# Performance work log

Measured on AMD Instinct MI355X. Metric: run time of the kernel, lower is better.

Reference implementation:

```python
import math
import jax, jax.numpy as jnp
from jax import lax

D_MODEL = 1024
BATCH = 16
SEQ = 256
DEPTH = 4
DEC_BATCH = 8
DEC_SEQ = 1024
PAST_LEN = 512

GRID_W = 64
D_BRANCH = D_MODEL // 2
S5_GROUP = 16
S5_GROUPS = D_BRANCH // S5_GROUP
S5_STATE = 64
N_DIR = 2
DH = 64
N_HEADS = D_BRANCH // (2 * DH)
DV = 2 * DH
POOL_WINDOWS = (2, 4, 8, 16)
POOL_GROUP = D_BRANCH // len(POOL_WINDOWS)
D_FF = ((8 * D_MODEL // 3 + 255) // 256) * 256
N_MOD = 9
N_BRANCH = 3
IN_W = 5 * D_BRANCH + N_BRANCH * D_MODEL
SPLITS = [D_BRANCH, 2 * D_BRANCH, 3 * D_BRANCH, 4 * D_BRANCH, 5 * D_BRANCH]
ROPE_BASE = 10000.0
EPS = 1e-6
Q_BLOCK = 128
DENSE_MAX_KEYS = 2048


def rmsnorm(x, g):
    xf = x.astype(jnp.float32)
    y = xf * lax.rsqrt(jnp.mean(xf * xf, axis=-1, keepdims=True) + EPS)
    return (y * g.astype(jnp.float32)).astype(x.dtype)


def swiglu(h, w_in, w_out):
    a, b = jnp.split(h @ w_in, 2, axis=-1)
    return (jax.nn.silu(a) * b) @ w_out


def adaln(cvec, w_mod, b_mod):
    m = jax.nn.silu(cvec) @ w_mod + b_mod
    return m.reshape(cvec.shape[0], 1, N_MOD, D_MODEL)


def axial_rope_tables(L):
    rows = L // GRID_W
    row = jnp.repeat(jnp.arange(rows, dtype=jnp.float32), GRID_W)
    col = jnp.tile(jnp.arange(GRID_W, dtype=jnp.float32), rows)
    n_freq = DH // 4
    inv = ROPE_BASE ** (-jnp.arange(n_freq, dtype=jnp.float32) / n_freq)
    ar = row[:, None] * inv
    ac = col[:, None] * inv
    return jnp.cos(ar), jnp.sin(ar), jnp.cos(ac), jnp.sin(ac)


def apply_rope(x, tabs):
    cr, sr, cc, sc = [t[None, :, None, None, :].astype(x.dtype) for t in tabs]

    def rot(y, cs, sn):
        y1, y2 = jnp.split(y, 2, axis=-1)
        return jnp.concatenate([y1 * cs - y2 * sn, y2 * cs + y1 * sn], axis=-1)

    xr, xc = jnp.split(x, 2, axis=-1)
    return jnp.concatenate([rot(xr, cr, sr), rot(xc, cc, sc)], axis=-1)


def cmul(ar, ai, br, bi):
    return ar * br - ai * bi, ar * bi + ai * br


def scan_combine(e1, e2):
    a1r, a1i, b1r, b1i = e1
    a2r, a2i, b2r, b2i = e2
    ar, ai = cmul(a2r, a2i, a1r, a1i)
    br, bi = cmul(a2r, a2i, b1r, b1i)
    return ar, ai, br + b2r, bi + b2i


def s5_mixer(u, lam_re, lam_im, log_dt, b_re, b_im, c_re, c_im, d_skip, w_glu, h0):
    f32 = jnp.float32
    bsz, L, _ = u.shape
    uf = u.astype(f32).reshape(bsz, L, S5_GROUPS, S5_GROUP)
    y = uf * d_skip.astype(f32).reshape(S5_GROUPS, S5_GROUP)
    finals = []
    for d in range(N_DIR):
        lr = lam_re[d].astype(f32)
        li = lam_im[d].astype(f32)
        dt = jnp.exp(log_dt[d].astype(f32))[:, None]
        mag = jnp.exp(lr * dt)
        abr = mag * jnp.cos(li * dt)
        abi = mag * jnp.sin(li * dt)
        den = lr * lr + li * li
        nr = abr - 1.0
        kr = (nr * lr + abi * li) / den
        ki = (abi * lr - nr * li) / den
        br = b_re[d].astype(f32)
        bi = b_im[d].astype(f32)
        bbr = kr[..., None] * br - ki[..., None] * bi
        bbi = kr[..., None] * bi + ki[..., None] * br
        xr = jnp.einsum('blgc,gpc->blgp', uf, bbr)
        xi = jnp.einsum('blgc,gpc->blgp', uf, bbi)
        ar = jnp.broadcast_to(abr, xr.shape)
        ai = jnp.broadcast_to(abi, xi.shape)
        cum_r, cum_i, hr, hi = lax.associative_scan(scan_combine, (ar, ai, xr, xi), axis=1, reverse=(d == 1))
        if h0 is None:
            end = L - 1 if d == 0 else 0
            finals.append(jnp.stack([hr[:, end], hi[:, end]], axis=1))
        else:
            h0r = h0[:, d, 0].astype(f32)[:, None]
            h0i = h0[:, d, 1].astype(f32)[:, None]
            hr = hr + cum_r * h0r - cum_i * h0i
            hi = hi + cum_r * h0i + cum_i * h0r
        y = y + jnp.einsum('gcp,blgp->blgc', c_re[d].astype(f32), hr) - jnp.einsum('gcp,blgp->blgc', c_im[d].astype(f32), hi)
    y = jax.nn.gelu(y.reshape(bsz, L, D_BRANCH)).astype(u.dtype)
    y = y * jax.nn.sigmoid(y @ w_glu)
    final = jnp.stack(finals, axis=1).astype(u.dtype) if h0 is None else None
    return y, final


def diff_attention(q, keys, vals, lam, lam_init, g):
    bsz, Lq = q.shape[0], q.shape[1]
    scale = DH ** -0.5

    def attend(qb):
        s = jnp.einsum('bqhmd,bkhmd->bhmqk', qb, keys).astype(jnp.float32) * scale
        p = jax.nn.softmax(s, axis=-1)
        a = (p[:, :, 0] - lam * p[:, :, 1]).astype(vals.dtype)
        return jnp.einsum('bhqk,bkhe->bqhe', a, vals)

    if keys.shape[1] >= DENSE_MAX_KEYS:
        nb = Lq // Q_BLOCK
        qb = jnp.moveaxis(q.reshape(bsz, nb, Q_BLOCK, N_HEADS, 2, DH), 1, 0)
        o = lax.map(attend, qb)
        o = jnp.moveaxis(o, 0, 1).reshape(bsz, Lq, N_HEADS, DV)
    else:
        o = attend(q)
    o = rmsnorm(o, g) * (1.0 - lam_init)
    return o.reshape(bsz, Lq, N_HEADS * DV)


def pool_mixer(z, w_pool, scale):
    bsz, L, _ = z.shape
    zf = z.astype(jnp.float32).reshape(bsz, L, len(POOL_WINDOWS), POOL_GROUP)
    cs = jnp.concatenate([jnp.zeros_like(zf[:, :1]), jnp.cumsum(zf, axis=1)], axis=1)
    t = jnp.arange(L)
    outs = []
    for gi, w in enumerate(POOL_WINDOWS):
        lo = jnp.clip(t - w // 2, 0, L)
        hi = jnp.clip(t - w // 2 + w, 0, L)
        csg = cs[:, :, gi]
        mean = (csg[:, hi] - csg[:, lo]) / (hi - lo).astype(jnp.float32)[None, :, None]
        outs.append(mean - zf[:, :, gi])
    pooled = jnp.stack(outs, axis=2).astype(z.dtype)
    y = jnp.einsum('blgc,gcd->blgd', pooled, w_pool).reshape(bsz, L, D_BRANCH)
    return y * scale


def token_mixer(h, lp, layer_idx, ctx):
    bsz, L, _ = h.shape
    u, q, k, v, z, g = jnp.split(h @ lp['w_in'], SPLITS, axis=-1)
    q = q.reshape(bsz, L, N_HEADS, 2, DH)
    k = k.reshape(bsz, L, N_HEADS, 2, DH)
    v = v.reshape(bsz, L, N_HEADS, DV)
    f32 = jnp.float32
    lam_init = 0.8 - 0.6 * math.exp(-0.3 * layer_idx)
    lam = (jnp.exp(jnp.sum(lp['lam_q1'].astype(f32) * lp['lam_k1'].astype(f32)))
           - jnp.exp(jnp.sum(lp['lam_q2'].astype(f32) * lp['lam_k2'].astype(f32))) + lam_init)
    s5_args = (lp['lam_re'], lp['lam_im'], lp['log_dt'], lp['b_re'], lp['b_im'], lp['c_re'], lp['c_im'], lp['d_skip'], lp['w_glu'])
    if ctx is None:
        ya, s_fin = s5_mixer(u, *s5_args, None)
        yb = diff_attention(q, k, v, lam, lam_init, lp['attn_norm_g'])
        new = (k, v, s_fin)
    else:
        k_ctx, v_ctx, s_ctx = ctx
        tabs = axial_rope_tables(L)
        q = apply_rope(q, tabs)
        k = apply_rope(k, tabs)
        ya, _ = s5_mixer(u, *s5_args, s_ctx)
        yb = diff_attention(q, jnp.concatenate([k, k_ctx], axis=1), jnp.concatenate([v, v_ctx], axis=1),
                            lam, lam_init, lp['attn_norm_g'])
        new = None
    yc = pool_mixer(z, lp['w_pool'], lp['pool_scale'])
    ys = jnp.stack([ya, yb, yc], axis=2)
    gates = jax.nn.sigmoid(g.reshape(bsz, L, N_BRANCH, D_MODEL))
    merged = jnp.sum(gates * jnp.einsum('blnc,ncd->blnd', ys, lp['w_branch']), axis=2)
    return merged @ lp['w_out'], new


def trunk_layer(x, mod, lp, layer_idx, ctx):
    ng = lp['norm_g']
    n = rmsnorm(x, ng[0]) * (1.0 + mod[..., 1, :]) + mod[..., 0, :]
    x = x + 0.5 * mod[..., 2, :] * swiglu(n, lp['w_ffn_in'][0], lp['w_ffn_out'][0])
    n = rmsnorm(x, ng[1]) * (1.0 + mod[..., 4, :]) + mod[..., 3, :]
    y, new = token_mixer(n, lp, layer_idx, ctx)
    x = x + mod[..., 5, :] * y
    n = rmsnorm(x, ng[2]) * (1.0 + mod[..., 7, :]) + mod[..., 6, :]
    x = x + 0.5 * mod[..., 8, :] * swiglu(n, lp['w_ffn_in'][1], lp['w_ffn_out'][1])
    return x, new


def setup_inputs(seed: int = 0) -> dict:
    key = jax.random.key(seed)
    keys = list(jax.random.split(key, 40))
    f32 = jnp.float32

    def nrm(shape, s):
        return jax.random.normal(keys.pop(), shape, f32) * s

    G, P = S5_GROUPS, S5_STATE
    return {
        'x_prompt': nrm((BATCH, SEQ, D_MODEL), 1.0),
        'x_sample': nrm((DEC_BATCH, DEC_SEQ, D_MODEL), 1.0),
        'cache_k': nrm((DEC_BATCH, DEPTH, PAST_LEN, N_HEADS, 2, DH), 1.0),
        'cache_v': nrm((DEC_BATCH, DEPTH, PAST_LEN, N_HEADS, DV), 1.0),
        'state_ssm': nrm((DEC_BATCH, DEPTH, N_DIR, 2, G, P), 0.3),
        'c': nrm((DEC_BATCH, D_MODEL), 1.0),
        'c_ctx': nrm((D_MODEL,), 1.0),
        'norm_g': 1.0 + nrm((DEPTH, 3, D_MODEL), 0.02),
        'w_mod': nrm((DEPTH, D_MODEL, N_MOD * D_MODEL), 0.3 * D_MODEL ** -0.5),
        'b_mod': nrm((DEPTH, N_MOD * D_MODEL), 0.02),
        'w_ffn_in': nrm((DEPTH, 2, D_MODEL, 2 * D_FF), D_MODEL ** -0.5),
        'w_ffn_out': nrm((DEPTH, 2, D_FF, D_MODEL), D_FF ** -0.5),
        'w_in': nrm((DEPTH, D_MODEL, IN_W), D_MODEL ** -0.5),
        'ssm_lam_re': -0.5 + nrm((DEPTH, N_DIR, G, P), 0.01),
        'ssm_lam_im': jnp.pi * jnp.arange(P, dtype=f32) + nrm((DEPTH, N_DIR, G, P), 0.01),
        'ssm_log_dt': jax.random.uniform(keys.pop(), (DEPTH, N_DIR, G), f32, math.log(1e-3), math.log(1e-1)),
        'ssm_b_re': nrm((DEPTH, N_DIR, G, P, S5_GROUP), (2 * S5_GROUP) ** -0.5),
        'ssm_b_im': nrm((DEPTH, N_DIR, G, P, S5_GROUP), (2 * S5_GROUP) ** -0.5),
        'ssm_c_re': nrm((DEPTH, N_DIR, G, S5_GROUP, P), 0.5),
        'ssm_c_im': nrm((DEPTH, N_DIR, G, S5_GROUP, P), 0.5),
        'ssm_d': nrm((DEPTH, D_BRANCH), 0.5),
        'w_glu': nrm((DEPTH, D_BRANCH, D_BRANCH), D_BRANCH ** -0.5),
        'lam_q1': nrm((DEPTH, DH), 0.1),
        'lam_k1': nrm((DEPTH, DH), 0.1),
        'lam_q2': nrm((DEPTH, DH), 0.1),
        'lam_k2': nrm((DEPTH, DH), 0.1),
        'attn_norm_g': 1.0 + nrm((DEPTH, DV), 0.02),
        'w_pool': nrm((DEPTH, len(POOL_WINDOWS), POOL_GROUP, POOL_GROUP), POOL_GROUP ** -0.5),
        'pool_scale': 1.0 + nrm((DEPTH, D_BRANCH), 0.02),
        'w_branch': nrm((DEPTH, N_BRANCH, D_BRANCH, D_MODEL), D_BRANCH ** -0.5),
        'w_out': nrm((DEPTH, D_MODEL, D_MODEL), D_MODEL ** -0.5),
        'final_norm_g': 1.0 + nrm((D_MODEL,), 0.02),
    }


def reference(x_prompt, x_sample, cache_k, cache_v, state_ssm, c, c_ctx, norm_g, w_mod, b_mod, w_ffn_in, w_ffn_out,
              w_in, ssm_lam_re, ssm_lam_im, ssm_log_dt, ssm_b_re, ssm_b_im, ssm_c_re, ssm_c_im, ssm_d, w_glu,
              lam_q1, lam_k1, lam_q2, lam_k2, attn_norm_g, w_pool, pool_scale, w_branch, w_out, final_norm_g):
    xp = x_prompt
    xs = x_sample
    new_k, new_v, new_s = [], [], []
    for l in range(DEPTH):
        lp = dict(norm_g=norm_g[l], w_ffn_in=w_ffn_in[l], w_ffn_out=w_ffn_out[l], w_in=w_in[l],
                  lam_re=ssm_lam_re[l], lam_im=ssm_lam_im[l], log_dt=ssm_log_dt[l],
# ... rest of the reference not shown
```

## Files before the change

kernel.hip:

```cpp
#include <hip/hip_runtime.h>
#include <hip/hip_cooperative_groups.h>
#include <cstdio>
namespace cg = cooperative_groups;

#ifndef COOP
#define COOP 1
#endif

#define LAS __attribute__((address_space(3)))
#define GAS __attribute__((address_space(1)))
typedef unsigned short bf16_t;
typedef short bf16x8 __attribute__((ext_vector_type(8)));
typedef short s16x4 __attribute__((ext_vector_type(4)));
typedef float f32x2 __attribute__((ext_vector_type(2)));
typedef float f32x4 __attribute__((ext_vector_type(4)));
typedef float f32x16 __attribute__((ext_vector_type(16)));
typedef unsigned u32x4 __attribute__((ext_vector_type(4)));
typedef unsigned u32x2 __attribute__((ext_vector_type(2)));
typedef __bf16 nbf16x2 __attribute__((ext_vector_type(2)));
#define DI __device__ __forceinline__

constexpr int T_CTX = 4096, T_ALL = 12288, DM = 1024, DFF = 2816, INW = 5632, NPH = 50;
constexpr size_t OFF_X = 0;
constexpr size_t OFF_N = OFF_X + 50331648;
constexpr size_t OFF_UH = OFF_N + 25165824;
constexpr size_t OFF_Q = OFF_UH + 138412032;
constexpr size_t OFF_K = OFF_Q + 12582912;
constexpr size_t OFF_V = OFF_K + 12582912;
constexpr size_t OFF_KC = OFF_V + 12582912;
constexpr size_t OFF_VC = OFF_KC + 16777216;
constexpr size_t OFF_YP = OFF_VC + 16777216;
constexpr size_t OFF_YA = OFF_YP + 50331648;
constexpr size_t OFF_YS = OFF_YA + 12582912;
constexpr size_t OFF_MOD = OFF_YS + 37748736;
constexpr size_t OFF_BB = OFF_MOD + 1327104;
constexpr size_t OFF_CM = OFF_BB + 1048576;
constexpr size_t OFF_AT = OFF_CM + 1048576;
constexpr size_t OFF_ROPE = OFF_AT + 131072;
constexpr size_t OFF_LAM = OFF_ROPE + 262144;
constexpr size_t OFF_W = OFF_LAM + 256;
constexpr size_t W_FI = 0;
constexpr size_t W_FO = W_FI + 11534336;
constexpr size_t W_IN = W_FO + 5767168;
constexpr size_t W_GLU = W_IN + 5767168;
constexpr size_t W_BR = W_GLU + 262144;
constexpr size_t W_OUT = W_BR + 1572864;
constexpr size_t W_P = W_OUT + 1048576;
constexpr size_t W_LAYER = W_P + 65536;
constexpr size_t OFF_BAR = OFF_W + 4 * W_LAYER * 2;
constexpr size_t WS_END = OFF_BAR + 16384;
constexpr int LDS_BYTES = 131072;

struct Params {
  const float* in[32];
  float* out;
  unsigned char* ws;
  int ph_lo, ph_hi;
};
struct InTab { const Params* pp; __device__ __forceinline__ const float* operator[](int i) const { asm volatile("" : "+s"(i)); return pp->in[i]; } };
struct Ctx { InTab in; float* out; unsigned char* ws; int wv; };

DI int opaque_tid(int wv) { int t = wv * 64 + (int)__builtin_amdgcn_mbcnt_hi(~0u, __builtin_amdgcn_mbcnt_lo(~0u, 0u)); asm volatile("" : "+v"(t)); return t; }
DI unsigned pk2(float lo, float hi) { f32x2 v = {lo, hi}; nbf16x2 b = __builtin_convertvector(v, nbf16x2); return __builtin_bit_cast(unsigned, b); }
DI float gldf(const float* p) { return *(const GAS float*)p; }
DI void gstf(float* p, float v) { *(GAS float*)p = v; }
DI float bf2f(unsigned short b) { return __uint_as_float(((unsigned)b) << 16); }
DI float bflo(unsigned u) { return __uint_as_float(u << 16); }
DI float bfhi(unsigned u) { return __uint_as_float(u & 0xffff0000u); }
DI float sigmoidf_(float x) { return __builtin_amdgcn_rcpf(1.f + __expf(-x)); }
DI float wave_sum(float v) {
#pragma unroll
  for (int o = 1; o < 64; o <<= 1) v += __shfl_xor(v, o);
  return v;
}
#define LDS_WAIT() asm volatile("s_waitcnt lgkmcnt(0)" ::: "memory")

namespace pg8 {
constexpr int BM = 256, BK = 64, HALF = 128, HTB = HALF * BK * 2, NXCD = 8, WGM = 8;
DI int lds_byte(int r, int c) { const int st = (r >> 4) * 2 + (c >> 5), rr = r & 15, cc = c & 31, ob = rr * 64 + cc * 2; return st * 1024 + (ob ^ (((ob >> 9) & 1) << 5)); }
DI void stage_rc(int b, int& R, int& C) { const int st = b / 1024, sb = b % 1024, swz = sb ^ (((sb >> 9) & 1) << 5); R = (st >> 1) * 16 + swz / 64; C = (st & 1) * 32 + (swz % 64) / 2; }
struct Unit { int pm, pn; };
struct Gemm { const bf16_t* A; const bf16_t* Bt; int M, N, K; };
struct StaticOrder {
  int nM, nN, nwg, G, c;
  DI void init(int M, int N, int G_, int c_) { nM = M / BM; nN = N / BM; nwg = nM * nN; G = G_; c = c_; }
  DI bool next(int i, Unit& u) const {
    const long L = (long)i * G + c; if (L >= nwg) return false;
    int wgid = (int)L; { const int q = nwg / NXCD, r = nwg % NXCD, xcd = wgid % NXCD, off = wgid / NXCD; wgid = (xcd < r ? xcd * (q + 1) : r * (q + 1) + (xcd - r) * q) + off; }
    const int nig = WGM * nN, gid = wgid / nig, fm = gid * WGM, gsz = (nM - fm) < WGM ? (nM - fm) : WGM;
    u.pm = fm + ((wgid % nig) % gsz); u.pn = (wgid % nig) / gsz; return true;
  }
};
struct BranchOrder {
  int G, c;
  DI bool next(int i, Unit& u) const { const int tile = (i / 3) * G + c; if (tile >= 192) return false; const int n = i % 3; u.pm = n * 48 + (tile >> 2); u.pn = n * 4 + (tile & 3); return true; }
};

template <class Epi, class Sched>
DI void gemm_phase(LAS unsigned char* lds, const Gemm g, const Sched& S, const Epi& E, int wv) {
  const int tid = opaque_tid(wv), wid = __builtin_amdgcn_readfirstlane(tid >> 6), lane = tid & 63, wr = wid >> 2, wc = wid & 3, fr = lane & 15, fq = lane >> 4;
  const int K = g.K, nt = K / BK;
  unsigned voffA[2], voffB[2];
#pragma unroll
  for (int i = 0; i < 2; ++i) { int R, C; stage_rc(tid * 16 + i * 8192, R, C); voffA[i] = (unsigned)(R * K + C) * 2u; voffB[i] = voffA[i]; }
  const size_t kstep = (size_t)(BK * 2);
  const size_t hstep = (size_t)HALF * K * 2;
  const size_t tstep = 2 * hstep;
  const unsigned ldsw = (unsigned)wid * 1024u;
  const int aoff = lds_byte(wr * 64 + fr, fq * 8), boff = lds_byte(wc * 32 + fr, fq * 8);
#define PG8_SA(b, h) (((b) * 2 + (h)) * HTB)
#define PG8_SB(b, h) ((4 + (b) * 2 + (h)) * HTB)
#define PG8_STAGE(bufoff, gbase, voff) do { _Pragma("unroll") for (int _i = 0; _i < 2; ++_i) \
    __builtin_amdgcn_global_load_lds((const unsigned*)((const char*)(gbase) + (voff)[_i]), (LAS unsigned*)(lds + (bufoff) + ldsw + _i * 8192), 16, 0, 0); } while (0)
#define PG8_LDA(dst, b, h) do { _Pragma("unroll") for (int m = 0; m < 4; ++m) _Pragma("unroll") for (int k = 0; k < 2; ++k) dst[m][k] = *(const LAS bf16x8*)(lds + PG8_SA(b, h) + aoff + m * 2048 + k * 1024); } while (0)
#define PG8_LDB(dst, b, h) do { _Pragma("unroll") for (int n = 0; n < 2; ++n) _Pragma("unroll") for (int k = 0; k < 2; ++k) dst[n][k] = *(const LAS bf16x8*)(lds + PG8_SB(b, h) + boff + n * 2048 + k * 1024); } while (0)
#define PG8_MMA(ai, bj, At, Bt) do { __builtin_amdgcn_s_setprio(1); _Pragma("unroll") for (int m = 0; m < 4; ++m) _Pragma("unroll") for (int n = 0; n < 2; ++n) _Pragma("unroll") for (int k = 0; k < 2; ++k) \
    acc[ai][bj][m][n] = __builtin_amdgcn_mfma_f32_16x16x32_bf16(Bt[n][k], At[m][k], acc[ai][bj][m][n], 0, 0, 0); __builtin_amdgcn_s_setprio(0); } while (0)
#define PG8_WAIT_V(n) asm volatile("s_waitcnt vmcnt(" #n ")" ::: "memory")
#define PG8_WAIT_L(n) asm volatile("s_waitcnt lgkmcnt(" #n ")" ::: "memory")
#define PG8_BAR __builtin_amdgcn_s_barrier()
#define PG8_SCHED __builtin_amdgcn_sched_barrier(0)
  Unit cur, nxt; int ui = 0;
  if (!S.next(0, cur)) return;
  f32x4 acc[2][2][4][2];
#pragma unroll
  for (int a = 0; a < 2; ++a)
#pragma unroll
    for (int b = 0; b < 2; ++b)
#pragma unroll
      for (int m = 0; m < 4; ++m)
#pragma unroll
        for (int n = 0; n < 2; ++n) acc[a][b][m][n] = (f32x4){0.f, 0.f, 0.f, 0.f};
  bf16x8 At[4][2], B0[2][2], B1[2][2];
  const char* cA = (const char*)g.A + (size_t)cur.pm * tstep; const char* cB = (const char*)g.Bt + (size_t)cur.pn * tstep;
  PG8_STAGE(PG8_SB(0, 0), cB, voffB); PG8_STAGE(PG8_SA(0, 0), cA, voffA); PG8_STAGE(PG8_SB(0, 1), cB + hstep, voffB); PG8_STAGE(PG8_SA(0, 1), cA + hstep, voffA);
  if (wr == 1) PG8_BAR;
  PG8_WAIT_V(4); PG8_BAR;
  PG8_STAGE(PG8_SB(1, 0), cB + kstep, voffB); PG8_STAGE(PG8_SA(1, 0), cA + kstep, voffA); PG8_STAGE(PG8_SB(1, 1), cB + hstep + kstep, voffB);
  PG8_WAIT_V(6); PG8_BAR;
  for (;;) {
    const bool has_next = S.next(ui + 1, nxt);
    const char* nA = has_next ? (const char*)g.A + (size_t)nxt.pm * tstep : cA; const char* nB = has_next ? (const char*)g.Bt + (size_t)nxt.pn * tstep : cB;
    for (int t = 0; t < nt; t += 2) {
      const bool last = (t == nt - 2);
      const char* a1 = cA + (size_t)(t + 1) * kstep;
      const char* a2 = last ? nA : cA + (size_t)(t + 2) * kstep; const char* b2 = last ? nB : cB + (size_t)(t + 2) * kstep;
      const char* a3 = a2 + kstep; const char* b3 = b2 + kstep;
      PG8_LDB(B0, 0, 0); PG8_SCHED; PG8_LDA(At, 0, 0); PG8_STAGE(PG8_SA(1, 1), a1 + hstep, voffA);
      PG8_WAIT_L(8); PG8_BAR; PG8_WAIT_L(0); PG8_MMA(0, 0, At, B0); PG8_BAR; PG8_SCHED;
      PG8_LDB(B1, 0, 1); PG8_STAGE(PG8_SB(0, 0), b2, voffB);
      PG8_BAR; PG8_WAIT_L(0); PG8_MMA(0, 1, At, B1); PG8_BAR;
      PG8_LDA(At, 0, 1); PG8_STAGE(PG8_SA(0, 0), a2, voffA);
      PG8_BAR; PG8_WAIT_L(0); PG8_MMA(1, 0, At, B0); PG8_BAR; PG8_SCHED;
      PG8_STAGE(PG8_SB(0, 1), b2 + hstep, voffB);
      PG8_WAIT_V(6); PG8_BAR; PG8_MMA(1, 1, At, B1); PG8_BAR;
      PG8_LDB(B0, 1, 0); PG8_SCHED; PG8_LDA(At, 1, 0); PG8_STAGE(PG8_SA(0, 1), a2 + hstep, voffA);
      PG8_WAIT_L(8); PG8_BAR; PG8_WAIT_L(0); PG8_MMA(0, 0, At, B0); PG8_BAR; PG8_SCHED;
      PG8_LDB(B1, 1, 1); PG8_STAGE(PG8_SB(1, 0), b3, voffB);
      PG8_BAR; PG8_WAIT_L(0); PG8_MMA(0, 1, At, B1); PG8_BAR;
      PG8_LDA(At, 1, 1); PG8_STAGE(PG8_SA(1, 0), a3, voffA);
      PG8_BAR; PG8_WAIT_L(0); PG8_MMA(1, 0, At, B0); PG8_BAR; PG8_SCHED;
      PG8_STAGE(PG8_SB(1, 1), b3 + hstep, voffB);
      PG8_WAIT_V(6); PG8_BAR; PG8_MMA(1, 1, At, B1); PG8_BAR;
    }
    E(acc, cur, wr, wc, fr, fq);
    if (!has_next) break;
#pragma unroll
    for (int a = 0; a < 2; ++a)
#pragma unroll
      for (int b = 0; b < 2; ++b)
#pragma unroll
        for (int m = 0; m < 4; ++m)
#pragma unroll
          for (int n = 0; n < 2; ++n) acc[a][b][m][n] = (f32x4){0.f, 0.f, 0.f, 0.f};
    cur = nxt; cA = nA; cB = nB; ++ui;
  }
  PG8_WAIT_V(0);
  if (wr == 0) PG8_BAR;
  PG8_BAR;
#undef PG8_SA
#undef PG8_SB
#undef PG8_STAGE
#undef PG8_LDA
#undef PG8_LDB
#undef PG8_MMA
#undef PG8_WAIT_V
#undef PG8_WAIT_L
#undef PG8_BAR
#undef PG8_SCHED
}
}
using pg8::Unit;

typedef f32x4 AccT[2][2][4][2];
DI void st_bf4(bf16_t* p, f32x4 v) { u32x2 w; w.x = pk2(v[0], v[1]); w.y = pk2(v[2], v[3]); *(GAS u32x2*)p = w; }
DI f32x4 ld_bf4(const bf16_t* p) { const u32x2 w = *(const GAS u32x2*)p; return (f32x4){bflo(w.x), bfhi(w.x), bflo(w.y), bfhi(w.y)}; }

struct EpiSwiglu {
  bf16_t* H;
  DI void operator()(const AccT& acc, const Unit& u, int wr, int wc, int fr, int fq) const {
    const int row0 = u.pm * 256 + wr * 64 + fr, col0 = u.pn * 128 + wc * 32 + 4 * fq;
#pragma unroll
    for (int ai = 0; ai < 2; ++ai)
#pragma unroll
      for (int m = 0; m < 4; ++m) {
        bf16_t* rowp = H + (size_t)(row0 + ai * 128 + m * 16) * DFF + col0;
#pragma unroll
        for (int n = 0; n < 2; ++n) {
          const f32x4 a = acc[ai][0][m][n], b = acc[ai][1][m][n]; f32x4 h;
#pragma unroll
          for (int j = 0; j < 4; ++j) h[j] = a[j] * sigmoidf_(a[j]) * b[j];
          st_bf4(rowp + n * 16, h);
        }
      }
  }
};
struct EpiResid {
  float* X; const float* modl; int gate_idx; float coef;
  DI void operator()(const AccT& acc, const Unit& u, int wr, int wc, int fr, int fq) const {
    const int mrow = u.pm < 16 ? 8 : ((u.pm - 16) >> 2);
    const int row0 = u.pm * 256 + wr * 64 + fr, col0 = u.pn * 256 + wc * 32 + 4 * fq;
    const float* gp = modl + (size_t)mrow * 9216 + gate_idx * 1024 + col0;
    f32x4 gv[2][2];
#pragma unroll
    for (int bj = 0; bj < 2; ++bj)
#pragma unroll
      for (int n = 0; n < 2; ++n) gv[bj][n] = *(const GAS f32x4*)(gp + bj * 128 + n * 16) * coef;
#pragma unroll
    for (int ai = 0; ai < 2; ++ai) {
      f32x4 xv[4][2][2];
#pragma unroll
      for (int m = 0; m < 4; ++m)
#pragma unroll
        for (int bj = 0; bj < 2; ++bj)
#pragma unroll
          for (int n = 0; n < 2; ++n) xv[m][bj][n] = *(const GAS f32x4*)(X + (size_t)(row0 + ai * 128 + m * 16) * DM + col0 + bj * 128 + n * 16);
#pragma unroll
      for (int m = 0; m < 4; ++m)
#pragma unroll
        for (int bj = 0; bj < 2; ++bj)
#pragma unroll
          for (int n = 0; n < 2; ++n) *(GAS f32x4*)(X + (size_t)(row0 + ai * 128 + m * 16) * DM + col0 + bj * 128 + n * 16) = xv[m][bj][n] + gv[bj][n] * acc[ai][bj][m][n];
    }
  }
};
struct EpiWin {
  bf16_t* U; bf16_t* Q; bf16_t* Kb; bf16_t* Vb; float* outk; float* outv; const float* rope; int layer;
  DI void operator()(const AccT& acc, const Unit& u, int wr, int wc, int fr, int fq) const {
    const int pn = u.pn, row0 = u.pm * 256 + wr * 64 + fr;
    const bool lat = u.pm >= 16;
    if (pn < 2 || pn >= 8) {
      const int col0 = pn * 256 + wc * 32 + 4 * fq;
#pragma unroll
      for (int ai = 0; ai < 2; ++ai)
#pragma unroll
        for (int m = 0; m < 4; ++m) {
          bf16_t* rowp = U + (size_t)(row0 + ai * 128 + m * 16) * INW + col0;
#pragma unroll
          for (int bj = 0; bj < 2; ++bj)
#pragma unroll
            for (int n = 0; n < 2; ++n) st_bf4(rowp + bj * 128 + n * 16, acc[ai][bj][m][n]);
        }
    } else if (pn < 6) {
      const bool isq = pn < 4;
      const int cq0 = (pn & 1) * 256 + wc * 32 + 4 * fq;
      const float scale = isq ? 0.125f * 1.4426950408889634f : 1.f;
      bf16_t* dstb = isq ? Q : Kb;
#pragma unroll
      for (int ai = 0; ai < 2; ++ai) {
        f32x4 csv[4], snv[4];
#pragma unroll
        for (int m = 0; m < 4; ++m) {
          csv[m] = (f32x4){1.f, 1.f, 1.f, 1.f}; snv[m] = (f32x4){0.f, 0.f, 0.f, 0.f};
          if (lat) {
            const int pos = (row0 + ai * 128 + m * 16 - T_CTX) & 1023;
            const float* rp = rope + (size_t)pos * 64 + ((wc & 1) * 16 + 4 * fq) * 2;
            const f32x4 r0 = *(const GAS f32x4*)rp, r1 = *(const GAS f32x4*)(rp + 4);
            csv[m] = (f32x4){r0[0], r0[2], r1[0], r1[2]}; snv[m] = (f32x4){r0[1], r0[3], r1[1], r1[3]};
          }
        }
#pragma unroll
        for (int m = 0; m < 4; ++m) {
          const int row = row0 + ai * 128 + m * 16;
          const f32x4 cs = csv[m], sn = snv[m];
#pragma unroll
          for (int bj = 0; bj < 2; ++bj) {
            const f32x4 y1 = acc[ai][bj][m][0], y2 = acc[ai][bj][m][1];
            const f32x4 o1 = y1 * cs - y2 * sn, o2 = y2 * cs + y1 * sn;
            bf16_t* d = dstb + (size_t)row * 512 + cq0 + bj * 128;
            st_bf4(d, o1 * scale); st_bf4(d + 16, o2 * scale);
            if (!isq && !lat) {
              float* o = outk + ((size_t)((row >> 8) * 4 + layer) * 256 + (row & 255)) * 512 + cq0 + bj * 128;
              *(GAS f32x4*)o = o1; *(GAS f32x4*)(o + 16) = o2;
            }
          }
        }
      }
    } else {
      const int cv0 = (pn & 1) * 256 + wc * 32 + 4 * fq;
#pragma unroll
      for (int ai = 0; ai < 2; ++ai)
#pragma unroll
        for (int m = 0; m < 4; ++m) {
          const int row = row0 + ai * 128 + m * 16;
#pragma unroll
          for (int bj = 0; bj < 2; ++bj)
#pragma unroll
            for (int n = 0; n < 2; ++n) {
              st_bf4(Vb + (size_t)row * 512 + cv0 + bj * 128 + n * 16, acc[ai][bj][m][n]);
              if (!lat) *(GAS f32x4*)(outv + ((size_t)((row >> 8) * 4 + layer) * 256 + (row & 255)) * 512 + cv0 + bj * 128 + n * 16) = acc[ai][bj][m][n];
            }
        }
    }
  }
};
struct EpiGlu {
  const bf16_t* ya; bf16_t* ys0;
  DI void operator()(const AccT& acc, const Unit& u, int wr, int wc, int fr, int fq) const {
    const int row0 = u.pm * 256 + wr * 64 + fr, col0 = u.pn * 256 + wc * 32 + 4 * fq;
#pragma unroll
    for (int ai = 0; ai < 2; ++ai) {
      u32x2 yv[4][2][2];
#pragma unroll
      for (int m = 0; m < 4; ++m)
#pragma unroll
        for (int bj = 0; bj < 2; ++bj)
#pragma unroll
          for (int n = 0; n < 2; ++n) yv[m][bj][n] = *(const GAS u32x2*)(ya + (size_t)(row0 + ai * 128 + m * 16) * 512 + col0 + bj * 128 + n * 16);
#pragma unroll
      for (int m = 0; m < 4; ++m)
#pragma unroll
        for (int bj = 0; bj < 2; ++bj)
#pragma unroll
          for (int n = 0; n < 2; ++n) {
            const u32x2 w = yv[m][bj][n]; const f32x4 y = {bflo(w.x), bfhi(w.x), bflo(w.y), bfhi(w.y)}, a = acc[ai][bj][m][n]; f32x4 o;
#pragma unroll
            for (int j = 0; j < 4; ++j) o[j] = y[j] * sigmoidf_(a[j]);
            st_bf4(ys0 + (size_t)(row0 + ai * 128 + m * 16) * 512 + col0 + bj * 128 + n * 16, o);
          }
    }
  }
};
struct EpiBranch {
  const bf16_t* U; float* MRG; bf16_t* MERGED;
  DI void operator()(const AccT& acc, const Unit& u, int wr, int wc, int fr, int fq) const {
    const int n3 = u.pm / 48, pm = u.pm - n3 * 48, pn = u.pn & 3;
    const int row0 = pm * 256 + wr * 64 + fr, col0 = pn * 256 + wc * 32 + 4 * fq;
#pragma unroll
    for (int ai = 0; ai < 2; ++ai)
#pragma unroll
      for (int mh = 0; mh < 2; ++mh) {
        u32x2 gt[2][2][2]; f32x4 mv[2][2][2];
#pragma unroll
        for (int m2 = 0; m2 < 2; ++m2)
#pragma unroll
          for (int bj = 0; bj < 2; ++bj)
#pragma unroll
            for (int n = 0; n < 2; ++n) {
              const int row = row0 + ai * 128 + (mh * 2 + m2) * 16;
              gt[m2][bj][n] = *(const GAS u32x2*)(U + (size_t)row * INW + 2560 + n3 * 1024 + col0 + bj * 128 + n * 16);
              mv[m2][bj][n] = n3 ? *(const GAS f32x4*)(MRG + (size_t)row * DM + col0 + bj * 128 + n * 16) : (f32x4){0.f, 0.f, 0.f, 0.f};
            }
#pragma unroll
        for (int m2 = 0; m2 < 2; ++m2)
#pragma unroll
          for (int bj = 0; bj < 2; ++bj)
#pragma unroll
            for (int n = 0; n < 2; ++n) {
              const int row = row0 + ai * 128 + (mh * 2 + m2) * 16;
              const u32x2 w = gt[m2][bj][n]; const f32x4 gg = {bflo(w.x), bfhi(w.x), bflo(w.y), bfhi(w.y)}, a = acc[ai][bj][mh * 2 + m2][n]; f32x4 o;
#pragma unroll
              for (int j = 0; j < 4; ++j) o[j] = mv[m2][bj][n][j] + sigmoidf_(gg[j]) * a[j];
              if (n3 < 2) *(GAS f32x4*)(MRG + (size_t)row * DM + col0 + bj * 128 + n * 16) = o;
              else st_bf4(MERGED + (size_t)row * DM + col0 + bj * 128 + n * 16, o);
            }
      }
  }
};

struct TrItem { const float* W; bf16_t* WT; int K, N, swiglu, item; };
DI void tr_load(const TrItem& t, int lane, float (&v)[32]) {
  const int nblk = t.N / 32, kb = t.item / nblk, nb = t.item % nblk, k0 = 64 * kb, n0 = 32 * nb;
#pragma unroll
  for (int i = 0; i < 32; ++i) { const int kk = 2 * i + (lane >> 5); v[i] = gldf(t.W + (size_t)(k0 + kk) * t.N + n0 + (lane & 31)); }
}
DI void tr_finish(const TrItem& t, int lane, const float (&v)[32], LAS float* scr) {
  const int nblk = t.N / 32, kb = t.item / nblk, nb = t.item % nblk, k0 = 64 * kb, n0 = 32 * nb;
#pragma unroll
  for (int i = 0; i < 32; ++i) { const int kk = 2 * i + (lane >> 5); scr[kk * 33 + (lane & 31)] = v[i]; }
  LDS_WAIT();
  const int c = lane & 7;
#pragma unroll
  for (int j = 0; j < 4; ++j) {
    const int n = (lane >> 3) + 8 * j; const LAS float* s = scr + (8 * c) * 33 + n;
    u32x4 o; o.x = pk2(s[0 * 33], s[1 * 33]); o.y = pk2(s[2 * 33], s[3 * 33]); o.z = pk2(s[4 * 33], s[5 * 33]); o.w = pk2(s[6 * 33], s[7 * 33]);
    int dr = n0 + n;
    if (t.swiglu) { const int isb = dr >= DFF, hh = isb ? dr - DFF : dr; dr = (hh >> 7) * 256 + isb * 128 + (hh & 127); }
    *(GAS u32x4*)(t.WT + (size_t)dr * t.K + k0 + 8 * c) = o;
  }
  LDS_WAIT();
}
DI TrItem tr_decode(const Ctx& p, int it) {
  constexpr int I_FI = 16 * 176, I_FO = 44 * 32, I_IN = 16 * 176, I_GLU = 8 * 16, I_BR = 8 * 32, I_OUT = 16 * 32, I_P = 2 * 4;
  constexpr int I_LAYER = 2 * I_FI + 2 * I_FO + I_IN + I_GLU + 3 * I_BR + I_OUT + 4 * I_P;
  const int l = it / I_LAYER; int r = it % I_LAYER;
  bf16_t* wl = (bf16_t*)(p.ws + OFF_W) + (size_t)l * W_LAYER;
  TrItem t;
  if (r < 2 * I_FI) { const int s = r / I_FI; t = TrItem{p.in[10] + (size_t)(l * 2 + s) * 1024 * 5632, wl + W_FI + (size_t)s * 5632 * 1024, 1024, 5632, 1, r % I_FI}; return t; } r -= 2 * I_FI;
  if (r < 2 * I_FO) { const int s = r / I_FO; t = TrItem{p.in[11] + (size_t)(l * 2 + s) * 2816 * 1024, wl + W_FO + (size_t)s * 1024 * 2816, 2816, 1024, 0, r % I_FO}; return t; } r -= 2 * I_FO;
  if (r < I_IN) { t = TrItem{p.in[12] + (size_t)l * 1024 * 5632, wl + W_IN, 1024, 5632, 0, r}; return t; } r -= I_IN;
  if (r < I_GLU) { t = TrItem{p.in[21] + (size_t)l * 512 * 512, wl + W_GLU, 512, 512, 0, r}; return t; } r -= I_GLU;
  if (r < 3 * I_BR) { const int s = r / I_BR; t = TrItem{p.in[29] + (size_t)(l * 3 + s) * 512 * 1024, wl + W_BR + (size_t)s * 1024 * 512, 512, 1024, 0, r % I_BR}; return t; } r -= 3 * I_BR;
  if (r < I_OUT) { t = TrItem{p.in[30] + (size_t)l * 1024 * 1024, wl + W_OUT, 1024, 1024, 0, r}; return t; } r -= I_OUT;
  { const int s = r / I_P; t = TrItem{p.in[27] + (size_t)(l * 4 + s) * 128 * 128, wl + W_P + (size_t)s * 128 * 128, 128, 128, 0, r % I_P}; return t; }
}
constexpr int TR_ITEMS = 4 * (2 * 16 * 176 + 2 * 44 * 32 + 16 * 176 + 8 * 16 + 3 * 8 * 32 + 16 * 32 + 4 * 2 * 4);

DI void tr_slice(const Ctx& p, LAS unsigned char* lds, int layer, int part) {
  const int tid = opaque_tid(p.wv), lane = tid & 63, wave = tid >> 6;
  const int G = gridDim.x, first = G > 64 ? 32 : 0;
  if ((int)blockIdx.x < first) return;
  constexpr int IL = TR_ITEMS / 4;
  const int lo = layer * IL + (part * IL) / 2, hi = layer * IL + ((part + 1) * IL) / 2;
  LAS float* scr = (LAS float*)(lds + wave * 8448);
  float va[32];
  for (int it = lo + ((int)blockIdx.x - first) * 8 + wave; it < hi; it += (G - first) * 8) {
    const TrItem t = tr_decode(p, it);
    tr_load(t, lane, va);
    tr_finish(t, lane, va, scr);
  }
}
DI void prep_phase(const Ctx& p, LAS unsigned char* lds) {
  const int tid = opaque_tid(p.wv), lane = tid & 63, wave = tid >> 6;
  unsigned char* ws = p.ws;
  for (int item = blockIdx.x; item < 144; item += gridDim.x) {
    const int l = item / 36, jc = item % 36;
    LAS float* sc = (LAS float*)lds;
    LAS float* red = sc + 9 * 1024;
    for (int i = tid; i < 9 * 1024; i += 512) { const int r = i >> 10, k = i & 1023; const float v = r < 8 ? gldf(p.in[5] + r * 1024 + k) : gldf(p.in[6] + k); sc[i] = v * sigmoidf_(v); }
    __syncthreads();
    const int j0 = jc * 256 + lane * 4;
    const float* w = p.in[8] + (size_t)l * 1024 * 9216 + (size_t)(wave * 128) * 9216 + j0;
    f32x4 acc[9];
#pragma unroll
    for (int r = 0; r < 9; ++r) acc[r] = (f32x4){0.f, 0.f, 0.f, 0.f};
    const LAS float* s0 = sc + wave * 128;
#pragma unroll 8
    for (int k = 0; k < 128; ++k) {
      const f32x4 wv = *(const GAS f32x4*)(w + (size_t)k * 9216);
#pragma unroll
      for (int r = 0; r < 9; ++r) acc[r] += wv * s0[r * 1024 + k];
    }
#pragma unroll
    for (int r = 0; r < 9; ++r) *(LAS f32x4*)(red + (wave * 9 + r) * 256 + lane * 4) = acc[r];
    __syncthreads();
    for (int o = tid; o < 9 * 256; o += 512) {
      const int r = o >> 8, col = o & 255; float s = 0.f;
#pragma unroll
      for (int w8 = 0; w8 < 8; ++w8) s += red[(w8 * 9 + r) * 256 + col];
      gstf((float*)(ws + OFF_MOD) + ((size_t)l * 9 + r) * 9216 + jc * 256 + col, s + gldf(p.in[9] + l * 9216 + jc * 256 + col));
    }
    __syncthreads();
  }
  {
    LAS float* scr = (LAS float*)(lds + wave * 8448);
    const int gw = blockIdx.x * 8 + wave, NGW = gridDim.x * 8;
    constexpr int TR0 = TR_ITEMS / 4;
    if (gw < TR0) {
      TrItem cur = tr_decode(p, gw); float va[32], vb[32];
      tr_load(cur, lane, va);
      for (int it = gw; it < TR0; it += 2 * NGW) {
        const bool h1 = it + NGW < TR0, h2 = it + 2 * NGW < TR0;
        TrItem nx = cur;
        if (h1) { nx = tr_decode(p, it + NGW); tr_load(nx, lane, vb); }
        tr_finish(cur, lane, va, scr);
        if (h1) {
          if (h2) { cur = tr_decode(p, it + 2 * NGW); tr_load(cur, lane, va); }
          tr_finish(nx, lane, vb, scr);
        }
      }
    }
  }
  const size_t gt = (size_t)blockIdx.x * 512 + tid, GT = (size_t)gridDim.x * 512;
  for (size_t i0 = gt; i0 < 2 * 1048576; i0 += 4 * GT) {
    f32x4 a[4], b[4];
#pragma unroll
    for (int q = 0; q < 4; ++q) {
      const size_t i = i0 + q * GT; if (i >= 2 * 1048576) { a[q] = (f32x4){0.f, 0.f, 0.f, 0.f}; b[q] = a[q]; continue; }
      const int which = i >= 1048576; const size_t e = (i & 1048575) * 8;
      const float* src = (which ? p.in[3] : p.in[2]) + e;
      a[q] = *(const GAS f32x4*)src; b[q] = *(const GAS f32x4*)(src + 4);
    }
#pragma unroll
    for (int q = 0; q < 4; ++q) {
      const size_t i = i0 + q * GT; if (i >= 2 * 1048576) continue;
      const int which = i >= 1048576; const size_t e = (i & 1048575) * 8;
      u32x4 o; o.x = pk2(a[q][0], a[q][1]); o.y = pk2(a[q][2], a[q][3]); o.z = pk2(b[q][0], b[q][1]); o.w = pk2(b[q][2], b[q][3]);
      *(GAS u32x4*)((bf16_t*)(ws + (which ? OFF_VC : OFF_KC)) + e) = o;
    }
  }
  for (size_t i = gt; i < 16384; i += GT) {
    const int pI = (int)(i & 63), ldg = (int)(i >> 6);
    const float lr = gldf(p.in[13] + i), li = gldf(p.in[14] + i), dt = expf(gldf(p.in[15] + ldg));
    const float mag = expf(lr * dt), abr = mag * cosf(li * dt), abi = mag * sinf(li * dt);
    const float den = lr * lr + li * li, nr = abr - 1.0f, kr = (nr * lr + abi * li) / den, ki = (abi * lr - nr * li) / den;
    float* at = (float*)(ws + OFF_AT) + i * 2; gstf(at, abr); gstf(at + 1, abi);
    bf16_t* bbp = (bf16_t*)(ws + OFF_BB) + (size_t)ldg * 2048;
    const float* bre = p.in[16] + i * 16; const float* bim = p.in[17] + i * 16;
    for (int c = 0; c < 16; c += 2) {
      const float br0 = gldf(bre + c), bi0 = gldf(bim + c), br1 = gldf(bre + c + 1), bi1 = gldf(bim + c + 1);
      *(GAS unsigned*)(bbp + (size_t)pI * 16 + c) = pk2(kr * br0 - ki * bi0, kr * br1 - ki * bi1);
      *(GAS unsigned*)(bbp + (size_t)(64 + pI) * 16 + c) = pk2(kr * bi0 + ki * br0, kr * bi1 + ki * br1);
    }
    bf16_t* cmp = (bf16_t*)(ws + OFF_CM) + (size_t)ldg * 2048;
    for (int c = 0; c < 16; ++c) {
      const float cr = gldf(p.in[18] + ((size_t)ldg * 16 + c) * 64 + pI), ci = gldf(p.in[19] + ((size_t)ldg * 16 + c) * 64 + pI);
      *(GAS unsigned*)(cmp + (size_t)c * 128 + 2 * pI) = pk2(cr, -ci);
    }
  }
  for (size_t i = gt; i < 32768; i += GT) {
    const int pos = (int)(i >> 5), j = (int)(i & 31);
    const float inv = powf(10000.0f, -(float)(j & 15) / 16.0f);
    const float ang = (float)(j < 16 ? (pos >> 6) : (pos & 63)) * inv;
    float* rp = (float*)(ws + OFF_ROPE) + i * 2; gstf(rp, cosf(ang)); gstf(rp + 1, sinf(ang));
  }
  if (gt < 4) {
// ... 320 lines not shown
    const u32x4 z = zz[W / 2];
    u32x4 o;
    o.x = pk2(s[0] * inv - bflo(z.x), s[1] * inv - bfhi(z.x)); o.y = pk2(s[2] * inv - bflo(z.y), s[3] * inv - bfhi(z.y));
    o.z = pk2(s[4] * inv - bflo(z.z), s[5] * inv - bfhi(z.z)); o.w = pk2(s[6] * inv - bflo(z.w), s[7] * inv - bfhi(z.w));
    Af[kk] = __builtin_bit_cast(bf16x8, o);
  }
  const bf16_t* Wp = (const bf16_t*)(ws + OFF_W) + (size_t)layer * W_LAYER + W_P + (size_t)g * 16384;
  bf16_t* yc = (bf16_t*)(ws + OFF_YS) + (size_t)2 * T_ALL * 512;
#pragma unroll
  for (int nb = 0; nb < 4; ++nb) {
    f32x16 acc;
#pragma unroll
    for (int i = 0; i < 16; ++i) acc[i] = 0.f;
#pragma unroll
    for (int kk = 0; kk < 8; ++kk) { const bf16x8 Bf = *(const GAS bf16x8*)(Wp + (size_t)(nb * 32 + r32) * 128 + h * 8 + 16 * kk); acc = MFMA32(Af[kk], Bf, acc); }
    const int dcol = g * 128 + nb * 32 + r32;
    const float sc = gldf(p.in[28] + layer * 512 + dcol);
#pragma unroll
    for (int i = 0; i < 16; ++i) { const int row = 8 * (i >> 2) + 4 * h + (i & 3); *(GAS bf16_t*)(yc + (size_t)(t0 + row) * 512 + dcol) = (bf16_t)(pk2(acc[i] * sc, 0.f) & 0xffffu); }
  }
}
DI void pool_item(const Ctx& p, int layer, int item) {
  const int tid = opaque_tid(p.wv), lane = tid & 63, wave = __builtin_amdgcn_readfirstlane(tid >> 6);
  const int wi = item * 8 + wave, tt = wi >> 2, g = wi & 3, t0 = tt * 32;
  if (g == 0) pool_body<2>(p, layer, 0, t0, lane);
  else if (g == 1) pool_body<4>(p, layer, 1, t0, lane);
  else if (g == 2) pool_body<8>(p, layer, 2, t0, lane);
  else pool_body<16>(p, layer, 3, t0, lane);
}

DI void mixer_item(const Ctx& p, int layer, int it, LAS unsigned char* lds) {
  if (it < 128) s5_item(p, layer, true, it >> 5, it & 31, lds);
  else if (it < 192) { const int j = it - 128; s5_item(p, layer, false, j >> 3, j & 7, lds); }
  else if (it < 448) { const int j = it - 192; attn_item(p, layer, true, j >> 5, (j >> 3) & 3, j & 7, lds); }
  else if (it < 576) { const int j = it - 448; attn_item(p, layer, false, j >> 3, (j >> 1) & 3, j & 1, lds); }
  else pool_item(p, layer, it - 576);
}
DI void mixer_phase(const Ctx& p, int layer, LAS unsigned char* lds) {
  constexpr int NIT = 576 + 192;
  const int Gd = gridDim.x, w = blockIdx.x;
  for (int r = 0;; ++r) {
    const int it = r * Gd + ((r & 1) ? Gd - 1 - w : w);
    if (r * Gd >= NIT) break;
    if (it < NIT) mixer_item(p, layer, it, lds);
  }
}

#define XB_TMO      128
#define XB_XCNT(j)  (256  + 64 * (j))
#define XB_XSUB(j)  (1280 + 64 * (j))
#define XB_XGEN(j)  (2304 + 64 * (j))
#define XB_TOP      3328
#define XB_TOPGEN   3392
#define XCD_BAR_WORDS 3456
#define XB_SPIN_CAP (1u << 22)
DI unsigned xb_ld(unsigned* p)              { return __hip_atomic_load(p, __ATOMIC_RELAXED, __HIP_MEMORY_SCOPE_AGENT); }
DI unsigned xb_add(unsigned* p, unsigned v) { return __hip_atomic_fetch_add(p, v, __ATOMIC_RELAXED, __HIP_MEMORY_SCOPE_AGENT); }
DI unsigned xb_xcc_id() { return (unsigned)__builtin_amdgcn_s_getreg((3 << 11) | 20) & 0xFu; }
#define XB_SPIN(cond, bar) do { unsigned _sp = 0; while (cond) { __builtin_amdgcn_s_sleep(1); \
    if ((++_sp & 255u) == 0u) { if (xb_ld(&(bar)[XB_TMO])) break; if (_sp > XB_SPIN_CAP) { atomicAdd(&(bar)[XB_TMO], 1u); break; } } } } while (0)
struct XcdBarrier { unsigned* bar; unsigned x; volatile LAS unsigned* st; int wv; };
DI XcdBarrier xcd_barrier_post(unsigned* bar, volatile LAS unsigned* st) {
  XcdBarrier b; b.bar = bar; b.x = xb_xcc_id(); b.st = st; b.wv = 0;
  if (threadIdx.x == 0) (void)xb_add(&bar[XB_XCNT(b.x)], 1u);
  return b;
}
DI void xcd_barrier_complete(unsigned* bar, unsigned x, unsigned& nloc, unsigned& nx) {
  const unsigned G = gridDim.x * gridDim.y * gridDim.z;
  unsigned sum, cnt, mine, sp = 0u;
  for (;;) {
    sum = 0u; cnt = 0u; mine = 0u;
#pragma unroll
    for (unsigned j = 0; j < 16; ++j) { const unsigned c = xb_ld(&bar[XB_XCNT(j)]); sum += c; cnt += (c > 0u) ? 1u : 0u; mine = (j == x) ? c : mine; }
    if (sum == G) break;
    __builtin_amdgcn_s_sleep(1);
    if ((++sp & 255u) == 0u) { if (xb_ld(&bar[XB_TMO])) break; if (sp > XB_SPIN_CAP) { atomicAdd(&bar[XB_TMO], 1u); break; } }
  }
  nloc = mine > 0u ? mine : 1u; nx = cnt > 0u ? cnt : 1u;
}
DI void xcd_barrier(const XcdBarrier& b) {
  asm volatile("s_waitcnt vmcnt(0)" ::: "memory");
  __syncthreads();
  if (b.wv == 0 && __builtin_amdgcn_mbcnt_hi(~0u, __builtin_amdgcn_mbcnt_lo(~0u, 0u)) == 0u) {
    unsigned* bar = b.bar;
    __builtin_amdgcn_s_waitcnt(0);
    unsigned nloc = b.st[0], nx = b.st[1];
    if (nloc == 0u) { xcd_barrier_complete(bar, b.x, nloc, nx); b.st[0] = nloc; b.st[1] = nx; }
    const unsigned old = xb_add(&bar[XB_XSUB(b.x)], 1u);
    const unsigned gen = old / nloc;
    if (old + 1u == (gen + 1u) * nloc) {
      __builtin_amdgcn_fence(__ATOMIC_RELEASE, "agent");
      asm volatile("s_waitcnt vmcnt(0)" ::: "memory");
      const unsigned og = xb_add(&bar[XB_TOP], 1u);
      const unsigned tg = og / nx;
      if (og + 1u == (tg + 1u) * nx) xb_add(&bar[XB_TOPGEN], 1u);
      else XB_SPIN(xb_ld(&bar[XB_TOPGEN]) == tg, bar);
      __builtin_amdgcn_fence(__ATOMIC_ACQUIRE, "agent");
      xb_add(&bar[XB_XGEN(b.x)], 1u);
      asm volatile("s_waitcnt vmcnt(0)" ::: "memory");
    } else {
      XB_SPIN(xb_ld(&bar[XB_XGEN(b.x)]) == gen, bar);
      __builtin_amdgcn_fence(__ATOMIC_ACQUIRE, "agent");
      asm volatile("s_waitcnt vmcnt(0)" ::: "memory");
    }
  }
  __syncthreads();
}

__global__ void __launch_bounds__(512, 2) fwd_megakernel(Params p0) {
  extern __shared__ __attribute__((aligned(16))) unsigned char shm[];
  LAS unsigned char* lds = (LAS unsigned char*)shm;
  const int G = gridDim.x, c = blockIdx.x;
  const int wv0 = __builtin_amdgcn_readfirstlane((int)threadIdx.x >> 6);
  __shared__ uint4 xb_words;
  if (threadIdx.x == 0) xb_words = make_uint4(0u, 0u, 0u, 0u);
  __syncthreads();
  XcdBarrier xb = xcd_barrier_post((unsigned*)(p0.ws + OFF_BAR), (volatile LAS unsigned*)&xb_words); xb.wv = wv0;
  for (int phi = p0.ph_lo; phi < p0.ph_hi; ++phi) {
    int ph = phi; asm volatile("" : "+s"(ph));
    Ctx p; p.in.pp = &p0; p.out = p0.out; p.ws = p0.ws; p.wv = wv0;
    asm volatile("" : "+s"(p.out)); asm volatile("" : "+s"(p.ws));
    unsigned char* ws = p.ws;
    if (ph == 0) prep_phase(p, lds);
    else if (ph == NPH - 1) norm_phase(p, 0, 0, false, true);
    else {
      const int layer = (ph - 1) / 12, s = (ph - 1) % 12;
      const bf16_t* wl = (const bf16_t*)(ws + OFF_W) + (size_t)layer * W_LAYER;
      const float* modl = (const float*)(ws + OFF_MOD) + (size_t)layer * 9 * 9216;
      bf16_t* Nb = (bf16_t*)(ws + OFF_N); bf16_t* UH = (bf16_t*)(ws + OFF_UH); float* X = (float*)(ws + OFF_X);
      if (s == 0) norm_phase(p, layer, 0, layer == 0, false);
      else if (s == 3) norm_phase(p, layer, 1, false, false);
      else if (s == 9) norm_phase(p, layer, 2, false, false);
      else if (s == 1 || s == 10) {
        const int f = s == 10;
        if (layer < 3) { tr_slice(p, lds, layer + 1, f); __syncthreads(); }
        pg8::Gemm g{Nb, wl + W_FI + (size_t)f * 5632 * 1024, T_ALL, 5632, 1024};
        pg8::StaticOrder S; S.init(g.M, g.N, G, c);
        EpiSwiglu E{UH};
        pg8::gemm_phase(lds, g, S, E, p.wv);
      } else if (s == 2 || s == 11) {
        const int f = s == 11;
        pg8::Gemm g{UH, wl + W_FO + (size_t)f * 1024 * 2816, T_ALL, 1024, 2816};
        pg8::StaticOrder S; S.init(g.M, g.N, G, c);
        EpiResid E{X, modl, f ? 8 : 2, 0.5f};
        pg8::gemm_phase(lds, g, S, E, p.wv);
      } else if (s == 4) {
        pg8::Gemm g{Nb, wl + W_IN, T_ALL, 5632, 1024};
        pg8::StaticOrder S; S.init(g.M, g.N, G, c);
        EpiWin E{UH, (bf16_t*)(ws + OFF_Q), (bf16_t*)(ws + OFF_K), (bf16_t*)(ws + OFF_V), p.out + 12582912, p.out + 12582912 + 8388608, (const float*)(ws + OFF_ROPE), layer};
        pg8::gemm_phase(lds, g, S, E, p.wv);
      } else if (s == 5) {
        mixer_phase(p, layer, lds);
      } else if (s == 6) {
        pg8::Gemm g{(const bf16_t*)(ws + OFF_YA), wl + W_GLU, T_ALL, 512, 512};
        pg8::StaticOrder S; S.init(g.M, g.N, G, c);
        EpiGlu E{(const bf16_t*)(ws + OFF_YA), (bf16_t*)(ws + OFF_YS)};
        pg8::gemm_phase(lds, g, S, E, p.wv);
      } else if (s == 7) {
        pg8::Gemm g{(const bf16_t*)(ws + OFF_YS), wl + W_BR, 3 * T_ALL, 3072, 512};
        pg8::BranchOrder S{G, c};
        EpiBranch E{UH, (float*)(ws + OFF_YP), Nb};
        pg8::gemm_phase(lds, g, S, E, p.wv);
      } else if (s == 8) {
        pg8::Gemm g{Nb, wl + W_OUT, T_ALL, 1024, 1024};
        pg8::StaticOrder S; S.init(g.M, g.N, G, c);
        EpiResid E{X, modl, 5, 1.0f};
        pg8::gemm_phase(lds, g, S, E, p.wv);
      }
    }
    if (phi + 1 < p0.ph_hi) { if (phi == p0.ph_lo) cg::this_grid().sync(); else xcd_barrier(xb); }
  }
}

extern "C" void kernel_launch(void* const* d_in, const int* in_sizes, int n_in, void* d_out, int out_size, void* d_ws, size_t ws_size, hipStream_t stream) {
  static int grid = 0;
  if (grid == 0) {
    int dev = 0, cus = 0, per_cu = 0;
    hipGetDevice(&dev);
    hipDeviceGetAttribute(&cus, hipDeviceAttributeMultiprocessorCount, dev);
    if (hipFuncSetAttribute((const void*)fwd_megakernel, hipFuncAttributeMaxDynamicSharedMemorySize, LDS_BYTES) != hipSuccess) fprintf(stderr, "hipFuncSetAttribute failed\n");
    hipOccupancyMaxActiveBlocksPerMultiprocessor(&per_cu, (const void*)fwd_megakernel, 512, LDS_BYTES);
    if (per_cu < 1) { fprintf(stderr, "occupancy query gave %d\n", per_cu); per_cu = 1; }
    (void)hipGetLastError();
    grid = cus * per_cu;
    if (ws_size < WS_END) fprintf(stderr, "workspace too small: %zu\n", ws_size);
  }
  if (hipMemsetAsync((unsigned char*)d_ws + OFF_BAR, 0, 16384, stream) != hipSuccess) fprintf(stderr, "memset failed\n");
  Params p{};
  for (int i = 0; i < 32; ++i) p.in[i] = (const float*)d_in[i];
  p.out = (float*)d_out; p.ws = (unsigned char*)d_ws;
#if COOP
  p.ph_lo = 0; p.ph_hi = NPH;
  void* args[] = {&p};
  hipError_t e = hipLaunchCooperativeKernel((const void*)fwd_megakernel, dim3(grid), dim3(512), args, LDS_BYTES, stream);
  if (e != hipSuccess) fprintf(stderr, "cooperative launch failed: %s (grid %d)\n", hipGetErrorString(e), grid);
#else
  for (int ph = 0; ph < NPH; ++ph) {
    p.ph_lo = ph; p.ph_hi = ph + 1;
    hipLaunchKernelGGL(fwd_megakernel, dim3(grid), dim3(512), LDS_BYTES, stream, p);
  }
#endif
}
```

Baseline: 4.489 ms.

## Overlap GLU GEMM with independent branch projections and defer S5 branch

Phase 6 now runs the GLU GEMM for branch A together with the branch-B and branch-C projection GEMMs as one virtual GEMM over a combined weight/activation layout. Phase 7 then only does branch A's projection, which depends on the GLU output. The merge order changes so that branch B stores first, then C accumulates, then A writes the final bf16 merged result. This is meant to balance work across the grid barrier between the two phases and cut idle tiles in the short GLU phase. It relies on the workspace and weights being laid out contiguously so the combined GEMM addressing holds.

Result: no change. 4.409 ms (-1.8%).

```diff
diff --git a/kernel.hip b/kernel.hip
--- a/kernel.hip
+++ b/kernel.hip
@@ -91,9 +91,26 @@
     u.pm = fm + ((wgid % nig) % gsz); u.pn = (wgid % nig) / gsz; return true;
   }
 };
-struct BranchOrder {
+struct MixAOrder {
   int G, c;
-  DI bool next(int i, Unit& u) const { const int tile = (i / 3) * G + c; if (tile >= 192) return false; const int n = i % 3; u.pm = n * 48 + (tile >> 2); u.pn = n * 4 + (tile & 3); return true; }
+  DI bool next(int i, Unit& u) const {
+    int job, sub;
+    if (G == 256) {
+      if (c < 192) { if (i >= 2) return false; job = c; sub = i; }
+      else { const int q = (c - 192) + 64 * i; if (i >= 2 || q >= 96) return false; job = 192 + q; sub = 0; }
+    } else {
+      const int np = c < 192 ? (191 - c) / G + 1 : 0;
+      if (i < 2 * np) { job = c + (i >> 1) * G; sub = i & 1; }
+      else { job = c + (np + (i - 2 * np)) * G; sub = 0; if (job >= 288) return false; }
+    }
+    if (job < 192) { const int n = 1 + sub; u.pm = 48 * (n + 1) + (job >> 2); u.pn = 2 + 4 * n + (job & 3); }
+    else { const int q = job - 192; u.pm = q >> 1; u.pn = q & 1; }
+    return true;
+  }
+};
+struct MixBOrder {
+  int G, c;
+  DI bool next(int i, Unit& u) const { const int tile = i * G + c; if (tile >= 192) return false; u.pm = 48 + (tile >> 2); u.pn = 2 + (tile & 3); return true; }
 };
 
 template <class Epi, class Sched>
@@ -341,10 +358,11 @@
     }
   }
 };
-struct EpiBranch {
-  const bf16_t* U; float* MRG; bf16_t* MERGED;
+struct EpiMix {
+  const bf16_t* U; float* MRG; bf16_t* MERGED; const bf16_t* ya; bf16_t* ys0;
   DI void operator()(const AccT& acc, const Unit& u, int wr, int wc, int fr, int fq) const {
-    const int n3 = u.pm / 48, pm = u.pm - n3 * 48, pn = u.pn & 3;
+    if (u.pm < 48) { EpiGlu eg{ya, ys0}; eg(acc, u, wr, wc, fr, fq); return; }
+    const int n3 = u.pm / 48 - 1, pm = u.pm - (n3 + 1) * 48, pn = (u.pn - 2) & 3;
     const int row0 = pm * 256 + wr * 64 + fr, col0 = pn * 256 + wc * 32 + 4 * fq;
 #pragma unroll
     for (int ai = 0; ai < 2; ++ai)
@@ -359,7 +377,7 @@
             for (int n = 0; n < 2; ++n) {
               const int row = row0 + ai * 128 + (mh * 2 + m2) * 16;
               gt[m2][bj][n] = *(const GAS u32x2*)(U + (size_t)row * INW + 2560 + n3 * 1024 + col0 + bj * 128 + n * 16);
-              mv[m2][bj][n] = n3 ? *(const GAS f32x4*)(MRG + (size_t)row * DM + col0 + bj * 128 + n * 16) : (f32x4){0.f, 0.f, 0.f, 0.f};
+              mv[m2][bj][n] = n3 != 1 ? *(const GAS f32x4*)(MRG + (size_t)row * DM + col0 + bj * 128 + n * 16) : (f32x4){0.f, 0.f, 0.f, 0.f};
             }
 #pragma unroll
         for (int m2 = 0; m2 < 2; ++m2)
@@ -371,7 +389,7 @@
               const u32x2 w = gt[m2][bj][n]; const f32x4 gg = {bflo(w.x), bfhi(w.x), bflo(w.y), bfhi(w.y)}, a = acc[ai][bj][mh * 2 + m2][n]; f32x4 o;
 #pragma unroll
               for (int j = 0; j < 4; ++j) o[j] = mv[m2][bj][n][j] + sigmoidf_(gg[j]) * a[j];
-              if (n3 < 2) *(GAS f32x4*)(MRG + (size_t)row * DM + col0 + bj * 128 + n * 16) = o;
+              if (n3 != 0) *(GAS f32x4*)(MRG + (size_t)row * DM + col0 + bj * 128 + n * 16) = o;
               else st_bf4(MERGED + (size_t)row * DM + col0 + bj * 128 + n * 16, o);
             }
       }
@@ -998,14 +1016,14 @@
       } else if (s == 5) {
         mixer_phase(p, layer, lds);
       } else if (s == 6) {
-        pg8::Gemm g{(const bf16_t*)(ws + OFF_YA), wl + W_GLU, T_ALL, 512, 512};
-        pg8::StaticOrder S; S.init(g.M, g.N, G, c);
-        EpiGlu E{(const bf16_t*)(ws + OFF_YA), (bf16_t*)(ws + OFF_YS)};
+        pg8::Gemm g{(const bf16_t*)(ws + OFF_YA), wl + W_GLU, 4 * T_ALL, 3584, 512};
+        pg8::MixAOrder S{G, c};
+        EpiMix E{UH, (float*)(ws + OFF_YP), Nb, (const bf16_t*)(ws + OFF_YA), (bf16_t*)(ws + OFF_YS)};
         pg8::gemm_phase(lds, g, S, E, p.wv);
       } else if (s == 7) {
-        pg8::Gemm g{(const bf16_t*)(ws + OFF_YS), wl + W_BR, 3 * T_ALL, 3072, 512};
-        pg8::BranchOrder S{G, c};
-        EpiBranch E{UH, (float*)(ws + OFF_YP), Nb};
+        pg8::Gemm g{(const bf16_t*)(ws + OFF_YA), wl + W_GLU, 4 * T_ALL, 3584, 512};
+        pg8::MixBOrder S{G, c};
+        EpiMix E{UH, (float*)(ws + OFF_YP), Nb, (const bf16_t*)(ws + OFF_YA), (bf16_t*)(ws + OFF_YS)};
         pg8::gemm_phase(lds, g, S, E, p.wv);
       } else if (s == 8) {
         pg8::Gemm g{Nb, wl + W_OUT, T_ALL, 1024, 1024};
```
